# Kernel optimization log

Measured on AMD Instinct MI355X. Metric: run time of the kernel, lower is better.

Reference implementation:

```python
"""Hybrid streaming-encoder block: parallel head groups (Hymba-style) combining a
chunk-causal gMLP spatial-gating mixer and an S5 diagonal complex state-space mixer,
followed by a dense SwiGLU FFN; pre-RMSNorm sub-layers, plain residual adds, final RMSNorm.

Inputs:  x (BATCH, SEQ, D_MODEL) float32, plus per-layer parameters stacked on a leading DEPTH axis.
Output:  (BATCH, SEQ, D_MODEL).
"""
import math
import jax, jax.numpy as jnp
from jax import lax

D_MODEL = 2048
BATCH = 1
SEQ = 8192
DEPTH = 1

CHUNK = 64
MIX_WIDTH = D_MODEL
A_WIDTH = MIX_WIDTH // 2
A_HEADS = 8
A_HEAD_DIM = A_WIDTH // A_HEADS
GMLP_BLOCK = 128
B_WIDTH = MIX_WIDTH - A_WIDTH
S5_GROUP_CH = 16
S5_GROUPS = B_WIDTH // S5_GROUP_CH
S5_STATE = 64
IN_WIDTH = 2 * A_WIDTH + B_WIDTH
D_FF = int(math.ceil((8 * D_MODEL / 3) / 256) * 256)
EPS = 1e-6


def rmsnorm(x, g):
    xf = x.astype(jnp.float32)
    y = xf * lax.rsqrt(jnp.mean(xf * xf, axis=-1, keepdims=True) + EPS)
    return (y * g.astype(jnp.float32)).astype(x.dtype)


def layernorm(x, g, b):
    xf = x.astype(jnp.float32)
    mu = jnp.mean(xf, axis=-1, keepdims=True)
    xc = xf - mu
    var = jnp.mean(xc * xc, axis=-1, keepdims=True)
    y = xc * lax.rsqrt(var + EPS) * g.astype(jnp.float32) + b.astype(jnp.float32)
    return y.astype(x.dtype)


def spatial_gating(z_u, z_v, ln_g, ln_b, w_s, b_s):
    """gMLP spatial gating u * (W_s v + b), per head, over 128-position blocks.
    z_u, z_v: (B, L, A_WIDTH); w_s: (A_HEADS, 128, 128); b_s: (A_HEADS, 128).
    W_s is masked chunk-causally inside each block: position i reads j iff j//CHUNK <= i//CHUNK."""
    bsz, seq, _ = z_u.shape
    nb = seq // GMLP_BLOCK
    v = layernorm(z_v, ln_g, ln_b).reshape(bsz, nb, GMLP_BLOCK, A_HEADS, A_HEAD_DIM)
    chunk_id = jnp.arange(GMLP_BLOCK) // CHUNK
    mask = chunk_id[:, None] >= chunk_id[None, :]
    w = jnp.where(mask[None], w_s, 0.0)
    v = jnp.einsum('hij,bnjhc->bnihc', w, v) + jnp.transpose(b_s)[None, None, :, :, None]
    return z_u * v.reshape(bsz, seq, A_WIDTH)


def _complex_linear_combine(e1, e2):
    a1r, a1i, b1r, b1i = e1
    a2r, a2i, b2r, b2i = e2
    return (a1r * a2r - a1i * a2i,
            a1r * a2i + a1i * a2r,
            a2r * b1r - a2i * b1i + b2r,
            a2r * b1i + a2i * b1r + b2i)


def s5_mixer(u, lam_re, lam_im, log_dt, b_re, b_im, c_re, c_im, d, w_glu):
    """S5: per group of 16 channels a 64-dim complex diagonal state, ZOH discretisation,
    associative scan over positions, y = Re(C s) + D u, then GELU and a per-group GLU.
    u: (B, L, B_WIDTH); lam_*: (G, P); log_dt: (G,); b_*: (G, P, H); c_*: (G, H, P);
    d: (B_WIDTH,); w_glu: (G, H, H)."""
    f32 = jnp.float32
    bsz, seq, _ = u.shape
    uf = u.astype(f32).reshape(bsz, seq, S5_GROUPS, S5_GROUP_CH)
    dt = jnp.exp(log_dt.astype(f32))[:, None]
    lr = lam_re.astype(f32)
    li = lam_im.astype(f32)
    mag = jnp.exp(lr * dt)
    ab_r = mag * jnp.cos(li * dt)
    ab_i = mag * jnp.sin(li * dt)
    den = lr * lr + li * li
    nr = ab_r - 1.0
    ni = ab_i
    co_r = (nr * lr + ni * li) / den
    co_i = (ni * lr - nr * li) / den
    br = b_re.astype(f32)
    bi = b_im.astype(f32)
    bb_r = co_r[..., None] * br - co_i[..., None] * bi
    bb_i = co_r[..., None] * bi + co_i[..., None] * br
    bu_r = jnp.einsum('blgh,gph->blgp', uf, bb_r)
    bu_i = jnp.einsum('blgh,gph->blgp', uf, bb_i)
    a_r = jnp.broadcast_to(ab_r, bu_r.shape)
    a_i = jnp.broadcast_to(ab_i, bu_i.shape)
    _, _, s_r, s_i = lax.associative_scan(_complex_linear_combine, (a_r, a_i, bu_r, bu_i), axis=1)
    y = (jnp.einsum('blgp,ghp->blgh', s_r, c_re.astype(f32))
         - jnp.einsum('blgp,ghp->blgh', s_i, c_im.astype(f32))
         + d.astype(f32).reshape(S5_GROUPS, S5_GROUP_CH) * uf)
    y = jax.nn.gelu(y, approximate=False)
    y = y * jax.nn.sigmoid(jnp.einsum('blgh,ghk->blgk', y, w_glu.astype(f32)))
    return y.reshape(bsz, seq, B_WIDTH).astype(u.dtype)


def setup_inputs(seed: int = 0) -> dict:
    key = jax.random.key(seed)
    ks = jax.random.split(key, 25)
    f32 = jnp.float32

    def nrm(k, shape, scale):
        return jax.random.normal(k, shape, f32) * scale

    L = DEPTH
    n = jnp.arange(S5_STATE, dtype=f32)
    return {
        "x": nrm(ks[0], (BATCH, SEQ, D_MODEL), 1.0),
        "norm_mix_g": 1.0 + nrm(ks[1], (L, D_MODEL), 0.02),
        "w_in": nrm(ks[2], (L, D_MODEL, IN_WIDTH), D_MODEL ** -0.5),
        "a_ln_g": 1.0 + nrm(ks[3], (L, A_WIDTH), 0.02),
        "a_ln_b": nrm(ks[4], (L, A_WIDTH), 0.02),
        "a_w_s": nrm(ks[5], (L, A_HEADS, GMLP_BLOCK, GMLP_BLOCK), GMLP_BLOCK ** -0.5),
        "a_b_s": 1.0 + nrm(ks[6], (L, A_HEADS, GMLP_BLOCK), 0.02),
        "s5_lambda_re": -0.5 + nrm(ks[7], (L, S5_GROUPS, S5_STATE), 0.01),
        "s5_lambda_im": jnp.pi * n + nrm(ks[8], (L, S5_GROUPS, S5_STATE), 0.01),
        "s5_log_dt": jax.random.uniform(ks[9], (L, S5_GROUPS), f32, math.log(1e-3), math.log(1e-1)),
        "s5_b_re": nrm(ks[10], (L, S5_GROUPS, S5_STATE, S5_GROUP_CH), (2 * S5_GROUP_CH) ** -0.5),
        "s5_b_im": nrm(ks[11], (L, S5_GROUPS, S5_STATE, S5_GROUP_CH), (2 * S5_GROUP_CH) ** -0.5),
        "s5_c_re": nrm(ks[12], (L, S5_GROUPS, S5_GROUP_CH, S5_STATE), S5_STATE ** -0.5),
        "s5_c_im": nrm(ks[13], (L, S5_GROUPS, S5_GROUP_CH, S5_STATE), S5_STATE ** -0.5),
        "s5_d": nrm(ks[14], (L, B_WIDTH), 1.0),
        "s5_w_glu": nrm(ks[15], (L, S5_GROUPS, S5_GROUP_CH, S5_GROUP_CH), S5_GROUP_CH ** -0.5),
        "out_norm_a_g": 1.0 + nrm(ks[16], (L, A_WIDTH), 0.02),
        "out_norm_b_g": 1.0 + nrm(ks[17], (L, B_WIDTH), 0.02),
        "w_out": nrm(ks[18], (L, MIX_WIDTH, D_MODEL), MIX_WIDTH ** -0.5),
        "norm_ffn_g": 1.0 + nrm(ks[19], (L, D_MODEL), 0.02),
        "w_gate": nrm(ks[20], (L, D_MODEL, D_FF), D_MODEL ** -0.5),
        "w_up": nrm(ks[21], (L, D_MODEL, D_FF), D_MODEL ** -0.5),
        "w_down": nrm(ks[22], (L, D_FF, D_MODEL), D_FF ** -0.5),
        "final_norm_g": 1.0 + nrm(ks[23], (D_MODEL,), 0.02),
    }


def reference(x, norm_mix_g, w_in, a_ln_g, a_ln_b, a_w_s, a_b_s, s5_lambda_re, s5_lambda_im,
              s5_log_dt, s5_b_re, s5_b_im, s5_c_re, s5_c_im, s5_d, s5_w_glu, out_norm_a_g,
              out_norm_b_g, w_out, norm_ffn_g, w_gate, w_up, w_down, final_norm_g):
    for l in range(DEPTH):
        h = jnp.einsum('bsd,de->bse', rmsnorm(x, norm_mix_g[l]), w_in[l])
        z = jax.nn.gelu(h[..., :2 * A_WIDTH], approximate=False)
        y_a = spatial_gating(z[..., :A_WIDTH], z[..., A_WIDTH:], a_ln_g[l], a_ln_b[l],
                             a_w_s[l], a_b_s[l])
        y_b = s5_mixer(h[..., 2 * A_WIDTH:], s5_lambda_re[l], s5_lambda_im[l], s5_log_dt[l],
                       s5_b_re[l], s5_b_im[l], s5_c_re[l], s5_c_im[l], s5_d[l],
                       s5_w_glu[l])
        mix = jnp.concatenate([rmsnorm(y_a, out_norm_a_g[l]),
                               rmsnorm(y_b, out_norm_b_g[l])], axis=-1)
        x = x + jnp.einsum('bse,ed->bsd', mix, w_out[l])
        hn = rmsnorm(x, norm_ffn_g[l])
        g = jnp.einsum('bsd,df->bsf', hn, w_gate[l])
        up = jnp.einsum('bsd,df->bsf', hn, w_up[l])
        x = x + jnp.einsum('bsf,fd->bsd', jax.nn.silu(g) * up, w_down[l])
    return rmsnorm(x, final_norm_g)
```

## Files before the change

### kernel.hip

```cpp
#include <hip/hip_runtime.h>
#include <cstdio>
#include <cstdint>
#include <cmath>
namespace pg8 {
#define PG8_LAS __attribute__((address_space(3)))
typedef unsigned short bf16_t;
typedef short bf16x8 __attribute__((ext_vector_type(8)));
typedef float f32x4 __attribute__((ext_vector_type(4)));
typedef unsigned u32x4 __attribute__((ext_vector_type(4)));
constexpr int BM = 256, BK = 64, HALF = 128, HTB = HALF * BK * 2  , STAGE_BYTES = 8 * HTB, NXCD = 8, WGM = 8;

__host__ __device__ __forceinline__ int lds_byte(int r, int c) { const int st = (r >> 4) * 2 + (c >> 5), rr = r & 15, cc = c & 31, ob = rr * 64 + cc * 2; return st * 1024 + (ob ^ (((ob >> 9) & 1) << 5)); }
__host__ __device__ __forceinline__ void stage_rc(int b, int& R, int& C) { const int st = b / 1024, sb = b % 1024, swz = sb ^ (((sb >> 9) & 1) << 5); R = (st >> 1) * 16 + swz / 64; C = (st & 1) * 32 + (swz % 64) / 2; }
__host__ __device__ __forceinline__ int perm32(int rho) { const int n = rho >> 4, i = rho & 15; return 8 * (i >> 2) + 4 * n + (i & 3); }

struct Unit { int pm, pn; };
struct Gemm { const bf16_t* A; const bf16_t* Bt; int M, N, K; };

struct StaticOrder {
    int nM, nN, nwg, G, c;
    __host__ __device__ void init(int M, int N, int G_, int c_) { nM = M / BM; nN = N / BM; nwg = nM * nN; G = G_; c = c_; }
    __host__ __device__ bool next(int i, Unit& u) const {
        const long L = (long)i * G + c; if (L >= nwg) return false;
        int wgid = (int)L; { const int q = nwg / NXCD, r = nwg % NXCD, xcd = wgid % NXCD, off = wgid / NXCD; wgid = (xcd < r ? xcd * (q + 1) : r * (q + 1) + (xcd - r) * q) + off; }
// ... 111 lines not shown
                const f32x4 s0 = *(const f32x4*)(X1ST + (size_t)row * 8), s1 = *(const f32x4*)(X1ST + (size_t)row * 8 + 4);
                const float r = __builtin_amdgcn_rsqf((((s0[0] + s0[1]) + (s0[2] + s0[3])) + ((s1[0] + s1[1]) + (s1[2] + s1[3]))) * (1.0f / P_DM) + P_EPS);
                float hv[8];
#pragma unroll
                for (int n = 0; n < 2; ++n)
#pragma unroll
                    for (int j = 0; j < 4; ++j) { const float g = acc[ai][0][m][n][j] * r, up = acc[ai][1][m][n][j] * r;
                        const float e = __builtin_amdgcn_exp2f(g * (-1.4426950408889634f)); hv[n * 4 + j] = g * __builtin_amdgcn_rcpf(1.0f + e) * up; }
                u32x4 w; w.x = cvt_pk_bf16(hv[0], hv[1]); w.y = cvt_pk_bf16(hv[2], hv[3]); w.z = cvt_pk_bf16(hv[4], hv[5]); w.w = cvt_pk_bf16(hv[6], hv[7]);
                *(u32x4*)(H + (size_t)row * P_DFF + col0) = w; }
    }
};

struct EpiDown {
    static constexpr bool PERM = false, AFTER_DRAIN = true, MIDK = false;
    float* out; float* X2ST;
    __device__ __forceinline__ void fused(f32x4 (&acc)[2][2][4][2], const Unit& u, int wr, int wc, int fr, int fq, PG8_LAS unsigned char* lds, int wid, int lane) const {
        PG8_LAS float* P = (PG8_LAS float*)lds;
        const int col0 = u.pn * BM + wc * 32 + 4 * fq;
#pragma unroll
        for (int ai = 0; ai < 2; ++ai)
#pragma unroll
            for (int m = 0; m < 4; ++m) { const int r = ai * HALF + wr * 64 + m * 16 + fr; const size_t off = (size_t)(u.pm * BM + r) * P_DM + col0; float q = 0.f;
#pragma unroll
                for (int bj = 0; bj < 2; ++bj)
#pragma unroll
                    for (int n = 0; n < 2; ++n) { const f32x4 xv = *(const f32x4*)(out + off + bj * HALF + n * 16); const f32x4 o = xv + acc[ai][bj][m][n];
                        *(f32x4*)(out + off + bj * HALF + n * 16) = o; q += (o[0] * o[0] + o[1] * o[1]) + (o[2] * o[2] + o[3] * o[3]); }
                q += __shfl_xor(q, 16); q += __shfl_xor(q, 32);
                if (fq == 0) P[r * 4 + wc] = q;
                if (m & 1) asm volatile("" ::: "memory"); }
        asm volatile("s_waitcnt lgkmcnt(0)" ::: "memory"); __builtin_amdgcn_s_barrier(); asm volatile("" ::: "memory");
        const int t = wid * 64 + lane;
        if (t < 256) X2ST[(size_t)(u.pm * BM + t) * 8 + u.pn] = (P[t * 4 + 0] + P[t * 4 + 1]) + (P[t * 4 + 2] + P[t * 4 + 3]);
    }
};

struct S5Order {
    int G, c;
    __device__ bool next(int i, Unit& u) const { const int L = i * G + c; if (L >= 128) return false; u.pm = L; u.pn = L >> 1; return true; }
    __device__ __forceinline__ void a_ready(const Unit&) const {}
    __device__ __forceinline__ void done(const Unit&) const {}
};
typedef short bf16x4 __attribute__((ext_vector_type(4)));
struct EpiS5 {
    static constexpr bool PERM = false, AFTER_DRAIN = true, MIDK = false;
    const bf16_t* AS; const float* dvec; const float* wglu; bf16_t* MIX; float* YBST;
    __device__ __forceinline__ void fused(f32x4 (&acc)[2][2][4][2], const Unit& u, int wr, int wc, int fr, int fq, PG8_LAS unsigned char* lds, int wid, int lane) const {
        const int g = u.pn; const int chunk0 = (u.pm & 1) * 256 + wr * 64 + fr;
        bf16x4 wf; { const float* wp = wglu + (size_t)(g * 16 + 4 * fq) * 16 + fr;
            const unsigned a = cvtpk_s(wp[0], wp[16]), b = cvtpk_s(wp[32], wp[48]); wf = __builtin_bit_cast(bf16x4, (u32x2){a, b}); }
        const f32x4 dv = *(const f32x4*)(dvec + g * 16 + 4 * fq);
#pragma unroll
        for (int ai = 0; ai < 2; ++ai)
#pragma unroll
            for (int m = 0; m < 4; ++m) { const int chunk = chunk0 + ai * HALF + m * 16; const bf16_t* arow = AS + (size_t)(g * P_NCHUNK + chunk) * P_ASK + 4 * fq;
#pragma unroll
                for (int bj = 0; bj < 2; ++bj)
#pragma unroll
                    for (int n = 0; n < 2; ++n) { const int t = 8 * bj + 2 * wc + n; const int pos = chunk * 16 + t;
                        const u32x2 uw = *(const u32x2*)(arow + t * 16);
                        f32x4 y = acc[ai][bj][m][n];
                        y[0] += dv[0] * __builtin_bit_cast(float, uw.x << 16); y[1] += dv[1] * __builtin_bit_cast(float, uw.x & 0xffff0000u);
                        y[2] += dv[2] * __builtin_bit_cast(float, uw.y << 16); y[3] += dv[3] * __builtin_bit_cast(float, uw.y & 0xffff0000u);
                        const f32x2 ya = gelu_pk((f32x2){y[0], y[1]}), yb = gelu_pk((f32x2){y[2], y[3]});
                        const bf16x4 yf = __builtin_bit_cast(bf16x4, (u32x2){cvtpk_s(ya.x, ya.y), cvtpk_s(yb.x, yb.y)});
                        const f32x4 z = __builtin_amdgcn_mfma_f32_16x16x16bf16_1k(wf, yf, (f32x4){0.f, 0.f, 0.f, 0.f}, 0, 0, 0);
                        f32x4 o;
                        o[0] = ya.x * __builtin_amdgcn_rcpf(1.0f + __builtin_amdgcn_exp2f(z[0] * (-1.4426950408889634f)));
                        o[1] = ya.y * __builtin_amdgcn_rcpf(1.0f + __builtin_amdgcn_exp2f(z[1] * (-1.4426950408889634f)));
                        o[2] = yb.x * __builtin_amdgcn_rcpf(1.0f + __builtin_amdgcn_exp2f(z[2] * (-1.4426950408889634f)));
                        o[3] = yb.y * __builtin_amdgcn_rcpf(1.0f + __builtin_amdgcn_exp2f(z[3] * (-1.4426950408889634f)));
                        u32x2 w; w.x = cvt_pk_bf16(o[0], o[1]); w.y = cvt_pk_bf16(o[2], o[3]);
                        *(u32x2*)(MIX + (size_t)pos * P_DM + P_AW + g * 16 + 4 * fq) = w;
                        float q = (o[0] * o[0] + o[1] * o[1]) + (o[2] * o[2] + o[3] * o[3]);
                        q += __shfl_xor(q, 16); q += __shfl_xor(q, 32);
                        if (fq == 0) YBST[(size_t)pos * 64 + g] = q; }
                asm volatile("" ::: "memory"); }
    }
};
template <class Epi, class Sched, bool ALIGN_EPI = false, bool SP2 = false>
__device__ __forceinline__ void gemm_phase(PG8_LAS unsigned char* lds, const Gemm g, const Sched& S, const Epi& E) {
    const int tid = threadIdx.x, wid = __builtin_amdgcn_readfirstlane(tid >> 6), lane = tid & 63, wr = wid >> 2, wc = wid & 3, fr = lane & 15, fq = lane >> 4;
    const int K = g.K, nt = K / BK;
    unsigned voffA[2], voffB[2];
#pragma unroll
    for (int i = 0; i < 2; ++i) { int R, C; stage_rc(tid * 16 + i * 8192, R, C); const int Rb = Epi::PERM ? ((R & ~31) + perm32(R & 31)) : R;
        voffA[i] = (unsigned)(R * K + C) * 2u; voffB[i] = (unsigned)(Rb * K + C) * 2u; }
    const size_t kstep = (size_t)(BK * 2);
    const size_t hstep = (size_t)HALF * K * 2;
    const size_t tstep = 2 * hstep;
    const unsigned ldsw = (unsigned)wid * 1024u;
    const int aoff = lds_byte(wr * 64 + fr, fq * 8), boff = lds_byte(wc * 32 + fr, fq * 8);
#define PG8_SA(b, h) (((b) * 2 + (h)) * HTB)
#define PG8_SB(b, h) ((4 + (b) * 2 + (h)) * HTB)
#define PG8_STAGE(bufoff, gbase, voff) do { _Pragma("unroll") for (int _i = 0; _i < 2; ++_i) \
        __builtin_amdgcn_global_load_lds((const unsigned*)((const char*)(gbase) + (voff)[_i]), (PG8_LAS unsigned*)(lds + (bufoff) + ldsw + _i * 8192), 16, 0, 0); } while (0)
#define PG8_LDA(dst, b, h) do { _Pragma("unroll") for (int m = 0; m < 4; ++m) _Pragma("unroll") for (int k = 0; k < 2; ++k) dst[m][k] = *(const PG8_LAS bf16x8*)(lds + PG8_SA(b, h) + aoff + m * 2048 + k * 1024); } while (0)
#define PG8_LDB(dst, b, h) do { _Pragma("unroll") for (int n = 0; n < 2; ++n) _Pragma("unroll") for (int k = 0; k < 2; ++k) dst[n][k] = *(const PG8_LAS bf16x8*)(lds + PG8_SB(b, h) + boff + n * 2048 + k * 1024); } while (0)
#define PG8_MMA(ai, bj, At, Bt) do { __builtin_amdgcn_s_setprio(1); _Pragma("unroll") for (int m = 0; m < 4; ++m) _Pragma("unroll") for (int n = 0; n < 2; ++n) _Pragma("unroll") for (int k = 0; k < 2; ++k) \
        acc[ai][bj][m][n] = __builtin_amdgcn_mfma_f32_16x16x32_bf16(Bt[n][k], At[m][k], acc[ai][bj][m][n], 0, 0, 0); __builtin_amdgcn_s_setprio(0); } while (0)
#define PG8_WAIT_V(n) asm volatile("s_waitcnt vmcnt(" #n ")" ::: "memory")
#define PG8_WAIT_L(n) asm volatile("s_waitcnt lgkmcnt(" #n ")" ::: "memory")
#define PG8_BAR __builtin_amdgcn_s_barrier()
#define PG8_SCHED __builtin_amdgcn_sched_barrier(0)
    Unit cur, nxt; int ui = 0;
    if (!S.next(0, cur)) return;
    f32x4 acc[2][2][4][2];
#pragma unroll
    for (int a = 0; a < 2; ++a)
#pragma unroll
        for (int b = 0; b < 2; ++b)
#pragma unroll
            for (int m = 0; m < 4; ++m)
#pragma unroll
                for (int n = 0; n < 2; ++n) acc[a][b][m][n] = (f32x4){0.f, 0.f, 0.f, 0.f};
    bf16x8 At[4][2], B0[2][2], B1[2][2];
    const char* cA = (const char*)g.A + (size_t)cur.pm * tstep; const char* cB = (const char*)g.Bt + (size_t)cur.pn * tstep;
    S.a_ready(cur);
    if constexpr (SP2) {
        PG8_STAGE(PG8_SB(0, 0), cB, voffB); PG8_STAGE(PG8_SB(0, 1), cB + hstep, voffB); PG8_STAGE(PG8_SA(0, 0), cA, voffA); PG8_STAGE(PG8_SA(0, 1), cA + hstep, voffA);
        if (wr == 1) PG8_BAR;
        PG8_WAIT_V(2); PG8_BAR;
        PG8_STAGE(PG8_SB(1, 0), cB + kstep, voffB); PG8_STAGE(PG8_SA(1, 0), cA + kstep, voffA); PG8_STAGE(PG8_SB(1, 1), cB + hstep + kstep, voffB);
        PG8_WAIT_V(6); PG8_BAR;
    } else {
        PG8_STAGE(PG8_SB(0, 0), cB, voffB); PG8_STAGE(PG8_SA(0, 0), cA, voffA); PG8_STAGE(PG8_SB(0, 1), cB + hstep, voffB); PG8_STAGE(PG8_SA(0, 1), cA + hstep, voffA);
        if (wr == 1) PG8_BAR;
        PG8_WAIT_V(4); PG8_BAR;
        PG8_STAGE(PG8_SB(1, 0), cB + kstep, voffB); PG8_STAGE(PG8_SA(1, 0), cA + kstep, voffA); PG8_STAGE(PG8_SB(1, 1), cB + hstep + kstep, voffB);
        PG8_WAIT_V(6); PG8_BAR;
// ... 126 lines not shown
    volatile LAS unsigned* st;
};

__device__ __forceinline__ XcdBarrier xcd_barrier_post(unsigned* bar, volatile LAS unsigned* st) {
    XcdBarrier b; b.bar = bar; b.x = xb_xcc_id(); b.st = st;
    if (threadIdx.x == 0) (void)xb_add(&bar[XB_XCNT(b.x)], 1u);
    return b;
}
__device__ __forceinline__ void xcd_barrier_complete(unsigned* bar, unsigned x, unsigned& nloc, unsigned& nx) {
    const unsigned G = gridDim.x * gridDim.y * gridDim.z;
    unsigned sum, cnt, mine, sp = 0u;
    for (;;) {
        sum = 0u; cnt = 0u; mine = 0u;
#pragma unroll
        for (unsigned j = 0; j < 16; ++j) { const unsigned c = xb_ld(&bar[XB_XCNT(j)]); sum += c; cnt += (c > 0u) ? 1u : 0u; mine = (j == x) ? c : mine; }
        if (sum == G) break;
        __builtin_amdgcn_s_sleep(1);
        if ((++sp & 255u) == 0u) { if (xb_ld(&bar[XB_TMO])) break; if (sp > XB_SPIN_CAP) { atomicAdd(&bar[XB_TMO], 1u); break; } }
    }
    nloc = mine > 0u ? mine : 1u; nx = cnt > 0u ? cnt : 1u;
}

__device__ __forceinline__ void xcd_barrier(const XcdBarrier& b) {
    asm volatile("s_waitcnt vmcnt(0)" ::: "memory");
    __syncthreads();
    if (threadIdx.x == 0) {
        unsigned* bar = b.bar;
        __builtin_amdgcn_s_waitcnt(0);
        unsigned nloc = b.st[0], nx = b.st[1];
        if (nloc == 0u) { xcd_barrier_complete(bar, b.x, nloc, nx); b.st[0] = nloc; b.st[1] = nx; }
        const unsigned old = xb_add(&bar[XB_XSUB(b.x)], 1u);
        const unsigned gen = old / nloc;
        if (old + 1u == (gen + 1u) * nloc) {
            __builtin_amdgcn_fence(__ATOMIC_RELEASE, "agent");
            asm volatile("s_waitcnt vmcnt(0)" ::: "memory");
            const unsigned og = xb_add(&bar[XB_TOP], 1u);
            const unsigned tg = og / nx;
            if (og + 1u == (tg + 1u) * nx) xb_add(&bar[XB_TOPGEN], 1u);
            else XB_SPIN(xb_ld(&bar[XB_TOPGEN]) == tg, bar);
            __builtin_amdgcn_fence(__ATOMIC_ACQUIRE, "agent");
            xb_add(&bar[XB_XGEN(b.x)], 1u);
            asm volatile("s_waitcnt vmcnt(0)" ::: "memory");
        } else {
            XB_SPIN(xb_ld(&bar[XB_XGEN(b.x)]) == gen, bar);
            __builtin_amdgcn_fence(__ATOMIC_ACQUIRE, "agent");
            asm volatile("s_waitcnt vmcnt(0)" ::: "memory");
        }
    }
    __syncthreads();
}

constexpr int CW_BAR = 4096;

struct Args { const float* in[24]; float* out; unsigned char* ws; int ph_lo, ph_hi; };

__device__ __forceinline__ void p0_transpose_item(const float* W, int K, int N, bf16_t* WT, int mode, const float* sc0, const float* sc1, int ksplit, LAS float* scr, int item, int lane) {
    const int nblk = N / 32, kb = item / nblk, nb = item % nblk, k0 = 64 * kb, n0 = 32 * nb;
#pragma unroll 8
    for (int i = 0; i < 32; ++i) { const int kk = 2 * i + (lane >> 5); scr[kk * 33 + (lane & 31)] = W[(size_t)(k0 + kk) * N + n0 + (lane & 31)]; }
    const int c = lane & 7;
    f32x4 sa = (f32x4){1.f, 1.f, 1.f, 1.f}, sb = sa;
    if (sc0) { const float* sp = (k0 < ksplit) ? (sc0 + k0) : (sc1 + (k0 - ksplit)); sa = *(const f32x4*)(sp + 8 * c); sb = *(const f32x4*)(sp + 8 * c + 4); }
    LDS_WAIT(); asm volatile("" ::: "memory");
#pragma unroll
    for (int j = 0; j < 4; ++j) { const int n = (lane >> 3) + 8 * j; const LAS float* s = scr + (8 * c) * 33 + n;
        u32x4 o; o.x = pk2(s[0 * 33] * sa[0], s[1 * 33] * sa[1]); o.y = pk2(s[2 * 33] * sa[2], s[3 * 33] * sa[3]); o.z = pk2(s[4 * 33] * sb[0], s[5 * 33] * sb[1]); o.w = pk2(s[6 * 33] * sb[2], s[7 * 33] * sb[3]);
        const int ng = n0 + n; const int row = (mode == 0) ? ng : (256 * (ng >> 7) + 128 * (mode - 1) + (ng & 127));
        *(u32x4*)(WT + (size_t)row * K + k0 + 8 * c) = o; }
    LDS_WAIT(); asm volatile("" ::: "memory");
}


__device__ __forceinline__ void cpowk(float lr, float li, float dt, int k, float& re, float& im) {
    const float mag = expf(lr * dt * (float)k), ang = li * dt * (float)k; re = mag * cosf(ang); im = mag * sinf(ang);
}
__device__ __forceinline__ void s5_co(float lr, float li, float dt, float& cor, float& coi) {
    float ar, ai; cpowk(lr, li, dt, 1, ar, ai);
    const float den = lr * lr + li * li, nr = ar - 1.0f, ni = ai; cor = (nr * lr + ni * li) / den; coi = (ni * lr - nr * li) / den;
}
struct S5P { const float *lam_re, *lam_im, *log_dt, *b_re, *b_im, *c_re, *c_im; };
__device__ __forceinline__ void p0_s5_kitem(const S5P& P, bf16_t* MQ, int g, int k, int lane) {
    const float dt = expf(P.log_dt[g]);
    float wr, wi; { const float lr = P.lam_re[g * 64 + lane], li = P.lam_im[g * 64 + lane]; float ar, ai, cor, coi; cpowk(lr, li, dt, k, ar, ai); s5_co(lr, li, dt, cor, coi); wr = ar * cor - ai * coi; wi = ar * coi + ai * cor; }
    const int kout = lane >> 2, h4 = (lane & 3) * 4;
    f32x4 acc = (f32x4){0.f, 0.f, 0.f, 0.f};
    for (int p = 0; p < 64; ++p) {
        const float pr = __shfl(wr, p), pi = __shfl(wi, p);
        const f32x4 br = *(const f32x4*)(P.b_re + (size_t)(g * 64 + p) * 16 + h4), bi = *(const f32x4*)(P.b_im + (size_t)(g * 64 + p) * 16 + h4);
        const float cr = P.c_re[(size_t)(g * 16 + kout) * 64 + p], ci = P.c_im[(size_t)(g * 16 + kout) * 64 + p];
        const f32x4 Wr = br * pr - bi * pi, Wi = bi * pr + br * pi;
        acc += Wr * cr - Wi * ci;
    }
    u32x2 w; w.x = pk2(acc[0], acc[1]); w.y = pk2(acc[2], acc[3]);
    bf16_t* base = MQ + (size_t)g * 256 * ASK;
    for (int tau = 0; tau + k < 16; ++tau) { const int t = tau + k;
        *(u32x2*)(base + (size_t)(t * 16 + kout) * ASK + tau * 16 + h4) = w;
        if (k > 0) *(u32x2*)(base + (size_t)(tau * 16 + kout) * ASK + t * 16 + h4) = (u32x2){0u, 0u}; }
}
__device__ __forceinline__ void p0_s5_qitem(const S5P& P, bf16_t* MQ, int g, int t, int lane) {
    const float dt = expf(P.log_dt[g]); const float lr = P.lam_re[g * 64 + lane], li = P.lam_im[g * 64 + lane];
    float ar, ai; cpowk(lr, li, dt, t + 1, ar, ai);
    bf16_t* base = MQ + ((size_t)g * 256 + t * 16) * ASK + 256 + lane;
#pragma unroll 4
    for (int kout = 0; kout < 16; ++kout) { const float cr = P.c_re[(size_t)(g * 16 + kout) * 64 + lane], ci = P.c_im[(size_t)(g * 16 + kout) * 64 + lane];
        base[(size_t)kout * ASK] = (bf16_t)f2bf(cr * ar - ci * ai); base[(size_t)kout * ASK + 64] = (bf16_t)f2bf(-(cr * ai + ci * ar)); }
}
__device__ __forceinline__ void p0_s5_pitem(const S5P& P, bf16_t* PT, float* A16, int g, int tau, int lane) {
// ... 37 lines not shown

    if (IN(0)) {
        LAS float* scr = (LAS float*)(lds + wave * 16384);
        const int gw = vcu * NWAVES + wave, NGW = G * NWAVES;
        constexpr int I_IN = (DM / 64) * (INW / 32), I_OUT = (DM / 64) * (DM / 32), I_G = (DM / 64) * (DFF / 32), I_D = (DFF / 64) * (DM / 32);
        constexpr int NITEMS = I_IN + I_OUT + 2 * I_G + I_D;
        for (int it = gw; it < NITEMS; it += NGW) {
            int r = it;
            if (r < I_IN) { p0_transpose_item(args.in[2], DM, INW, Win_t, 0, args.in[1], args.in[1], DM, scr, r, lane); continue; } r -= I_IN;
            if (r < I_OUT) { p0_transpose_item(args.in[18], DM, DM, Wout_t, 0, args.in[16], args.in[17], AW, scr, r, lane); continue; } r -= I_OUT;
            if (r < I_G) { p0_transpose_item(args.in[20], DM, DFF, Wgu_t, 1, args.in[19], args.in[19], DM, scr, r, lane); continue; } r -= I_G;
            if (r < I_G) { p0_transpose_item(args.in[21], DM, DFF, Wgu_t, 2, args.in[19], args.in[19], DM, scr, r, lane); continue; } r -= I_G;
            p0_transpose_item(args.in[22], DFF, DM, Wd_t, 0, nullptr, nullptr, 0, scr, r, lane);
        }
        for (int m = gw; m < SEQ; m += NGW) {
            const f32x4* xr = (const f32x4*)(x + (size_t)m * DM) + lane;
            f32x4 v[8]; float s = 0.f;
#pragma unroll
            for (int j = 0; j < 8; ++j) { v[j] = xr[64 * j]; s += (v[j].x * v[j].x + v[j].y * v[j].y) + (v[j].z * v[j].z + v[j].w * v[j].w); }
            const float r = 1.0f / sqrtf(wave_sum(s) * (1.0f / DM) + EPS);
            unsigned long long* o8 = (unsigned long long*)(XN + (size_t)m * DM) + lane;
#pragma unroll
            for (int j = 0; j < 8; ++j) o8[64 * j] = (unsigned long long)pk2(v[j].x * r, v[j].y * r) | ((unsigned long long)pk2(v[j].z * r, v[j].w * r) << 32);
        }

        {
            const S5P SP{args.in[7], args.in[8], args.in[9], args.in[10], args.in[11], args.in[12], args.in[13]};
            for (int it = gw; it < 3 * 1024 + 64; it += NGW) {
                if (it < 1024) p0_s5_kitem(SP, MQ, it >> 4, it & 15, lane);
                else if (it < 2048) p0_s5_qitem(SP, MQ, (it - 1024) >> 4, it & 15, lane);
                else if (it < 3072) p0_s5_pitem(SP, PT, A16, (it - 2048) >> 4, it & 15, lane);
                else { const int b = it - 3072; const float* wsrc = args.in[5] + (size_t)b * 2048;
                    for (int e = lane; e < 2048; e += 64) { const int i = ((b & 7) * 16) + (e >> 7), j = e & 127; WM[(size_t)b * 2048 + e] = (bf16_t)(((j >> 6) <= (i >> 6)) ? f2bf(wsrc[e]) : 0u); } }
            }
        }
    }

    SEAM(0);

    if (IN(1)) {
        pg8::Gemm g{XN, Win_t, SEQ, INW, DM}; pg8::StaticOrder S; S.init(SEQ, INW, G, bx);
        pg8::EpiIn E{Ub, Vb, AS, LNST};
        pg8::gemm_phase<pg8::EpiIn, pg8::StaticOrder, true, true>(lds, g, S, E);
    }


    SEAM(1);

    if (IN(2)) {
        typedef short bf16x8 __attribute__((ext_vector_type(8)));
        const float* lng = args.in[3]; const float* lnb = args.in[4]; const float* bsp = args.in[6];
        LAS bf16_t* vT = (LAS bf16_t*)lds;
        const int fr = lane & 15, fq = lane >> 4;
        for (int item = bx; item < 512; item += G) {
            const int n = item >> 3, h = item & 7;
            {
                const int p = tid >> 2, cq = tid & 3; const int row = n * 128 + p;
                float s = 0.f, ss = 0.f;
#pragma unroll
                for (int i = 0; i < 8; ++i) { const f32x4 t4 = *(const f32x4*)(LNST + (size_t)row * 32 + i * 4); s += t4[0] + t4[2]; ss += t4[1] + t4[3]; }
                const float mean = s * (1.0f / AW); const float rstd = 1.0f / sqrtf(ss * (1.0f / AW) - mean * mean + EPS);
#pragma unroll
                for (int c8 = 0; c8 < 4; ++c8) { const int cl = cq * 32 + c8 * 8; const int ch = h * 128 + cl;
                    const u32x4 vw = *(const u32x4*)(Vb + (size_t)row * AW + ch);
                    const f32x4 g0 = *(const f32x4*)(lng + ch), g1 = *(const f32x4*)(lng + ch + 4), b0 = *(const f32x4*)(lnb + ch), b1 = *(const f32x4*)(lnb + ch + 4);
                    float vv[8]; vv[0] = __builtin_bit_cast(float, vw.x << 16); vv[1] = __builtin_bit_cast(float, vw.x & 0xffff0000u); vv[2] = __builtin_bit_cast(float, vw.y << 16); vv[3] = __builtin_bit_cast(float, vw.y & 0xffff0000u);
                    vv[4] = __builtin_bit_cast(float, vw.z << 16); vv[5] = __builtin_bit_cast(float, vw.z & 0xffff0000u); vv[6] = __builtin_bit_cast(float, vw.w << 16); vv[7] = __builtin_bit_cast(float, vw.w & 0xffff0000u);
#pragma unroll
                    for (int e = 0; e < 8; ++e) { const float gg = e < 4 ? g0[e] : g1[e - 4], bb = e < 4 ? b0[e] : b1[e - 4];
                        vT[(cl + e) * 136 + p] = (bf16_t)f2bf((vv[e] - mean) * rstd * gg + bb); } }
            }
            __syncthreads();
            {
                f32x4 acc[8];
#pragma unroll
                for (int nt = 0; nt < 8; ++nt) acc[nt] = (f32x4){0.f, 0.f, 0.f, 0.f};
                const int nk = (wave < 4) ? 2 : 4;
                const bf16_t* wrow = WM + ((size_t)h * 128 + wave * 16 + fr) * 128 + 8 * fq;
                for (int kk = 0; kk < nk; ++kk) {
                    const bf16x8 bfr = *(const bf16x8*)(wrow + 32 * kk);
#pragma unroll
                    for (int nt = 0; nt < 8; ++nt) { const bf16x8 afr = *(const LAS bf16x8*)(vT + (16 * nt + fr) * 136 + 32 * kk + 8 * fq);
                        acc[nt] = __builtin_amdgcn_mfma_f32_16x16x32_bf16(afr, bfr, acc[nt], 0, 0, 0); }
                }
                const int pos = n * 128 + wave * 16 + fr; const float bsv = bsp[h * 128 + wave * 16 + fr]; float q = 0.f;
#pragma unroll
                for (int nt = 0; nt < 8; ++nt) { const int c0 = h * 128 + 16 * nt + 4 * fq;
                    const u32x2 uw = *(const u32x2*)(Ub + (size_t)pos * AW + c0);
                    const float y0 = __builtin_bit_cast(float, uw.x << 16) * (acc[nt][0] + bsv), y1 = __builtin_bit_cast(float, uw.x & 0xffff0000u) * (acc[nt][1] + bsv);
                    const float y2 = __builtin_bit_cast(float, uw.y << 16) * (acc[nt][2] + bsv), y3 = __builtin_bit_cast(float, uw.y & 0xffff0000u) * (acc[nt][3] + bsv);
                    u32x2 w; w.x = pg8::cvt_pk_bf16(y0, y1); w.y = pg8::cvt_pk_bf16(y2, y3);
                    *(u32x2*)(MIX + (size_t)pos * DM + c0) = w; q += (y0 * y0 + y1 * y1) + (y2 * y2 + y3 * y3); }
                q += __shfl_xor(q, 16); q += __shfl_xor(q, 32);
                if (fq == 0) YAST[(size_t)pos * 8 + h] = q;
            }
            __syncthreads();
        }
        const int gw = vcu * NWAVES + wave, NGW = G * NWAVES;
        for (int it = gw; it < 1024; it += NGW) {
            const int g = it >> 4, c0 = (it & 15) * 32;
            f32x4 acc[2][8];
#pragma unroll
            for (int mt = 0; mt < 2; ++mt)
#pragma unroll
                for (int nt = 0; nt < 8; ++nt) acc[mt][nt] = (f32x4){0.f, 0.f, 0.f, 0.f};
            const bf16_t* ap = AS + (size_t)(g * NCHUNK + c0 + fr) * ASK + 8 * fq; const bf16_t* bp = PT + (size_t)(g * 128 + fr) * 256 + 8 * fq;
#pragma unroll 2
            for (int ks = 0; ks < 8; ++ks) {
                const bf16x8 a0 = *(const bf16x8*)(ap + 32 * ks), a1 = *(const bf16x8*)(ap + (size_t)16 * ASK + 32 * ks);
#pragma unroll
                for (int nt = 0; nt < 8; ++nt) { const bf16x8 b = *(const bf16x8*)(bp + (size_t)(16 * nt) * 256 + 32 * ks);
                    acc[0][nt] = __builtin_amdgcn_mfma_f32_16x16x32_bf16(a0, b, acc[0][nt], 0, 0, 0); acc[1][nt] = __builtin_amdgcn_mfma_f32_16x16x32_bf16(a1, b, acc[1][nt], 0, 0, 0); }
            }
#pragma unroll
            for (int mt = 0; mt < 2; ++mt)
#pragma unroll
                for (int nt = 0; nt < 8; ++nt)
#pragma unroll
                    for (int r = 0; r < 4; ++r) Eb[(size_t)(g * NCHUNK + c0 + 16 * mt + 4 * fq + r) * 128 + 16 * nt + fr] = acc[mt][nt][r];
        }
    }

    SEAM(2);

    if (IN(3)) {
        if (wave == 0 && bx < NG) {
            const int g = bx; const float a16r = A16[(g * 64 + lane) * 2], a16i = A16[(g * 64 + lane) * 2 + 1];
            float sr = 0.f, si = 0.f;
            for (int c0 = 0; c0 < NCHUNK; c0 += 8) {
                float er[8], ei[8];
#pragma unroll
                for (int i = 0; i < 8; ++i) { er[i] = Eb[(size_t)(g * NCHUNK + c0 + i) * 128 + lane]; ei[i] = Eb[(size_t)(g * NCHUNK + c0 + i) * 128 + 64 + lane]; }
#pragma unroll
                for (int i = 0; i < 8; ++i) { bf16_t* sp = AS + (size_t)(g * NCHUNK + c0 + i) * ASK + 256 + lane;
                    sp[0] = (bf16_t)f2bf(sr); sp[64] = (bf16_t)f2bf(si);
                    const float nr = a16r * sr - a16i * si + er[i], ni = a16r * si + a16i * sr + ei[i]; sr = nr; si = ni; }
            }
        }
    }

    SEAM(3);

    if (IN(4)) {
        pg8::Gemm g{AS, MQ, NG * NCHUNK, 256, ASK}; pg8::S5Order S{G, bx};
        pg8::EpiS5 E{AS, args.in[14], args.in[15], MIX, YBST};
        pg8::gemm_phase<pg8::EpiS5, pg8::S5Order, false, true>(lds, g, S, E);
    }

    SEAM(4);

    if (IN(5)) {
        pg8::StaticOrder S; S.init(SEQ, DM, G, bx); pg8::Unit u0;
        if (S.next(0, u0) && tid < 256) {
            const int row = u0.pm * 256 + tid; float sa = 0.f, sb = 0.f;
            { const f32x4 a0 = *(const f32x4*)(YAST + (size_t)row * 8), a1 = *(const f32x4*)(YAST + (size_t)row * 8 + 4); sa = ((a0[0] + a0[1]) + (a0[2] + a0[3])) + ((a1[0] + a1[1]) + (a1[2] + a1[3])); }
#pragma unroll 4
            for (int i = 0; i < 16; ++i) { const f32x4 b4 = *(const f32x4*)(YBST + (size_t)row * 64 + i * 4); sb += (b4[0] + b4[1]) + (b4[2] + b4[3]); }
            const float ra = 1.0f / sqrtf(sa * (1.0f / AW) + EPS), rb = 1.0f / sqrtf(sb * (1.0f / BW) + EPS);
            ((LAS float*)(lds + pg8::XT_RHO))[tid] = ra / rb; ((LAS float*)(lds + pg8::XT_RB))[tid] = rb;
        }
        __syncthreads();
        pg8::Gemm g{MIX, Wout_t, SEQ, DM, DM};
        pg8::EpiOut E{x, out, XN  , X1ST};
        pg8::gemm_phase<pg8::EpiOut, pg8::StaticOrder, false, true>(lds, g, S, E);
    }

    SEAM(5);

    if (IN(6)) {
        pg8::Gemm g{XN, Wgu_t, SEQ, 2 * DFF, DM}; pg8::StaticOrder S; S.init(SEQ, 2 * DFF, G, bx);
        pg8::EpiGU E{Hb, X1ST};
        pg8::gemm_phase<pg8::EpiGU, pg8::StaticOrder, true, true>(lds, g, S, E);
    }

    SEAM(6);

    if (IN(7)) {
        pg8::Gemm g{Hb, Wd_t, SEQ, DM, DFF}; pg8::StaticOrder S; S.init(SEQ, DM, G, bx);
        pg8::EpiDown E{out, X2ST};
        pg8::gemm_phase<pg8::EpiDown, pg8::StaticOrder, false, true>(lds, g, S, E);
    }

    SEAM(7);

    if (IN(8)) {
        const int gw = vcu * NWAVES + wave, NGW = G * NWAVES; const float* gf = args.in[23];
        for (int m = gw; m < SEQ; m += NGW) {
            const f32x4 s0 = *(const f32x4*)(X2ST + (size_t)m * 8), s1 = *(const f32x4*)(X2ST + (size_t)m * 8 + 4);
            const float r = 1.0f / sqrtf((((s0[0] + s0[1]) + (s0[2] + s0[3])) + ((s1[0] + s1[1]) + (s1[2] + s1[3]))) * (1.0f / DM) + EPS);
            f32x4* xr = (f32x4*)(out + (size_t)m * DM) + lane; const f32x4* gr = (const f32x4*)gf + lane;
#pragma unroll
            for (int j = 0; j < 8; ++j) { f32x4 v = xr[64 * j]; const f32x4 gg = gr[64 * j]; xr[64 * j] = v * r * gg; }
        }
    }
#undef IN
}

extern "C" void kernel_launch(void* const* d_in, const int* in_sizes, int n_in, void* d_out, int out_size, void* d_ws, size_t ws_size, hipStream_t stream) {
    static int grid = 0;
    if (grid == 0) {
        if (n_in != 24 || in_sizes[0] != SEQ * DM || out_size != SEQ * DM || ws_size < WS_END) { fprintf(stderr, "kernel_launch: unexpected shapes (n_in %d, in0 %d, out %d, ws %zu)\n", n_in, n_in > 0 ? in_sizes[0] : -1, out_size, ws_size); grid = -1; return; }
        int dev = 0, cus = 0;
        if (hipGetDevice(&dev) != hipSuccess || hipDeviceGetAttribute(&cus, hipDeviceAttributeMultiprocessorCount, dev) != hipSuccess) { grid = -1; return; }
        if (hipFuncSetAttribute((const void*)mk_fwd, hipFuncAttributeMaxDynamicSharedMemorySize, LDS_BYTES) != hipSuccess) { fprintf(stderr, "kernel_launch: hipFuncSetAttribute failed\n"); grid = -1; return; }
        (void)hipGetLastError();
        grid = cus;
    }
    if (grid < 0) return;
    Args a{};
    for (int i = 0; i < 24; ++i) a.in[i] = (const float*)d_in[i];
    a.out = (float*)d_out; a.ws = (unsigned char*)d_ws;
    auto run = [&](int lo, int hi) { a.ph_lo = lo; a.ph_hi = hi; hipLaunchKernelGGL(mk_fwd, dim3(grid), dim3(NWAVES * 64), LDS_BYTES, stream, a); };
#ifndef MK_N_LAUNCHES
#define MK_N_LAUNCHES 1
#endif
#if MK_N_LAUNCHES == 1
    if (hipMemsetAsync((char*)d_ws + WS_CTL, 0, 32768, stream) != hipSuccess) { fprintf(stderr, "kernel_launch: hipMemsetAsync failed\n"); return; }
    run(0, 9);
#else
    for (int p = 0; p < 9; ++p) run(p, p + 1);
#endif
}
```

Measured before the change: 904.3 us.

## Fuse S5 chunk-state GEMM, scan and output GEMM per group into one phase

```diff
diff --git a/kernel.hip b/kernel.hip
--- a/kernel.hip
+++ b/kernel.hip
@@ -187,17 +187,25 @@
             const unsigned a = cvtpk_s(wp[0], wp[16]), b = cvtpk_s(wp[32], wp[48]); wf = __builtin_bit_cast(bf16x4, (u32x2){a, b}); }
         const f32x4 dv = *(const f32x4*)(dvec + g * 16 + 4 * fq);
 #pragma unroll
-        for (int ai = 0; ai < 2; ++ai)
-#pragma unroll
-            for (int m = 0; m < 4; ++m) { const int chunk = chunk0 + ai * HALF + m * 16; const bf16_t* arow = AS + (size_t)(g * P_NCHUNK + chunk) * P_ASK + 4 * fq;
+        for (int ai = 0; ai < 2; ++ai) {
+            u32x2 uw[4][2][2];
+#pragma unroll
+            for (int m = 0; m < 4; ++m) { const bf16_t* arow = AS + (size_t)(g * P_NCHUNK + chunk0 + ai * HALF + m * 16) * P_ASK + 4 * fq;
 #pragma unroll
                 for (int bj = 0; bj < 2; ++bj)
 #pragma unroll
+                    for (int n = 0; n < 2; ++n) uw[m][bj][n] = *(const u32x2*)(arow + (8 * bj + 2 * wc + n) * 16); }
+            asm volatile("" ::: "memory");
+#pragma unroll
+            for (int m = 0; m < 4; ++m) { const int chunk = chunk0 + ai * HALF + m * 16;
+#pragma unroll
+                for (int bj = 0; bj < 2; ++bj)
+#pragma unroll
                     for (int n = 0; n < 2; ++n) { const int t = 8 * bj + 2 * wc + n; const int pos = chunk * 16 + t;
-                        const u32x2 uw = *(const u32x2*)(arow + t * 16);
+                        const u32x2 w2 = uw[m][bj][n];
                         f32x4 y = acc[ai][bj][m][n];
-                        y[0] += dv[0] * __builtin_bit_cast(float, uw.x << 16); y[1] += dv[1] * __builtin_bit_cast(float, uw.x & 0xffff0000u);
-                        y[2] += dv[2] * __builtin_bit_cast(float, uw.y << 16); y[3] += dv[3] * __builtin_bit_cast(float, uw.y & 0xffff0000u);
+                        y[0] += dv[0] * __builtin_bit_cast(float, w2.x << 16); y[1] += dv[1] * __builtin_bit_cast(float, w2.x & 0xffff0000u);
+                        y[2] += dv[2] * __builtin_bit_cast(float, w2.y << 16); y[3] += dv[3] * __builtin_bit_cast(float, w2.y & 0xffff0000u);
                         const f32x2 ya = gelu_pk((f32x2){y[0], y[1]}), yb = gelu_pk((f32x2){y[2], y[3]});
                         const bf16x4 yf = __builtin_bit_cast(bf16x4, (u32x2){cvtpk_s(ya.x, ya.y), cvtpk_s(yb.x, yb.y)});
                         const f32x4 z = __builtin_amdgcn_mfma_f32_16x16x16bf16_1k(wf, yf, (f32x4){0.f, 0.f, 0.f, 0.f}, 0, 0, 0);
@@ -210,8 +218,8 @@
                         *(u32x2*)(MIX + (size_t)pos * P_DM + P_AW + g * 16 + 4 * fq) = w;
                         float q = (o[0] * o[0] + o[1] * o[1]) + (o[2] * o[2] + o[3] * o[3]);
                         q += __shfl_xor(q, 16); q += __shfl_xor(q, 32);
-                        if (fq == 0) YBST[(size_t)pos * 64 + g] = q; }
-                asm volatile("" ::: "memory"); }
+                        if (fq == 0) YBST[(size_t)pos * 64 + g] = q; } }
+            asm volatile("" ::: "memory"); }
     }
 };
 template <class Epi, class Sched, bool ALIGN_EPI = false, bool SP2 = false>
@@ -444,7 +452,7 @@
 
 constexpr int CW_BAR = 4096;
 
-struct Args { const float* in[24]; float* out; unsigned char* ws; int ph_lo, ph_hi; };
+struct Args { const float* in[24]; float* out; unsigned char* ws; int ph_lo, ph_hi, sub, pad; };
 
 __device__ __forceinline__ void p0_transpose_item(const float* W, int K, int N, bf16_t* WT, int mode, const float* sc0, const float* sc1, int ksplit, LAS float* scr, int item, int lane) {
     const int nblk = N / 32, kb = item / nblk, nb = item % nblk, k0 = 64 * kb, n0 = 32 * nb;
@@ -588,7 +596,9 @@
         const float* lng = args.in[3]; const float* lnb = args.in[4]; const float* bsp = args.in[6];
         LAS bf16_t* vT = (LAS bf16_t*)lds;
         const int fr = lane & 15, fq = lane >> 4;
-        for (int item = bx; item < 512; item += G) {
+        const bool split = (G > 128);
+        const int sp0 = split ? (bx >= 128 ? bx - 128 : 512) : bx, spstep = split ? (G - 128) : G;
+        for (int item = (args.sub == 2 ? 512 : sp0); item < 512; item += spstep) {
             const int n = item >> 3, h = item & 7;
             {
                 const int p = tid >> 2, cq = tid & 3; const int row = n * 128 + p;
@@ -632,58 +642,81 @@
             }
             __syncthreads();
         }
-        const int gw = vcu * NWAVES + wave, NGW = G * NWAVES;
-        for (int it = gw; it < 1024; it += NGW) {
-            const int g = it >> 4, c0 = (it & 15) * 32;
-            f32x4 acc[2][8];
-#pragma unroll
-            for (int mt = 0; mt < 2; ++mt)
-#pragma unroll
-                for (int nt = 0; nt < 8; ++nt) acc[mt][nt] = (f32x4){0.f, 0.f, 0.f, 0.f};
-            const bf16_t* ap = AS + (size_t)(g * NCHUNK + c0 + fr) * ASK + 8 * fq; const bf16_t* bp = PT + (size_t)(g * 128 + fr) * 256 + 8 * fq;
-#pragma unroll 2
-            for (int ks = 0; ks < 8; ++ks) {
-                const bf16x8 a0 = *(const bf16x8*)(ap + 32 * ks), a1 = *(const bf16x8*)(ap + (size_t)16 * ASK + 32 * ks);
-#pragma unroll
-                for (int nt = 0; nt < 8; ++nt) { const bf16x8 b = *(const bf16x8*)(bp + (size_t)(16 * nt) * 256 + 32 * ks);
-                    acc[0][nt] = __builtin_amdgcn_mfma_f32_16x16x32_bf16(a0, b, acc[0][nt], 0, 0, 0); acc[1][nt] = __builtin_amdgcn_mfma_f32_16x16x32_bf16(a1, b, acc[1][nt], 0, 0, 0); }
+        for (int L = (args.sub == 1 ? 128 : bx); L < 128; L += G) {
+            const int g = L >> 1, half = L & 1;
+            float* Ep = (float*)(ws + WS_XN) + (size_t)L * (NCHUNK * 128);
+            {
+                const int row = tid >> 2, qtr = tid & 3;
+                const u32x4* src = (const u32x4*)(PT + (size_t)(g * 128 + row) * 256 + qtr * 64);
+                u32x4 t8[8];
+#pragma unroll
+                for (int i = 0; i < 8; ++i) t8[i] = src[i];
+                LAS u32x4* dst = (LAS u32x4*)(lds + row * 528 + qtr * 128);
+#pragma unroll
+                for (int i = 0; i < 8; ++i) dst[i] = t8[i];
             }
-#pragma unroll
-            for (int mt = 0; mt < 2; ++mt)
-#pragma unroll
-                for (int nt = 0; nt < 8; ++nt)
-#pragma unroll
-                    for (int r = 0; r < 4; ++r) Eb[(size_t)(g * NCHUNK + c0 + 16 * mt + 4 * fq + r) * 128 + 16 * nt + fr] = acc[mt][nt][r];
-        }
-    }
-
-    SEAM(2);
-
-    if (IN(3)) {
-        if (wave == 0 && bx < NG) {
-            const int g = bx; const float a16r = A16[(g * 64 + lane) * 2], a16i = A16[(g * 64 + lane) * 2 + 1];
-            float sr = 0.f, si = 0.f;
-            for (int c0 = 0; c0 < NCHUNK; c0 += 8) {
-                float er[8], ei[8];
-#pragma unroll
-                for (int i = 0; i < 8; ++i) { er[i] = Eb[(size_t)(g * NCHUNK + c0 + i) * 128 + lane]; ei[i] = Eb[(size_t)(g * NCHUNK + c0 + i) * 128 + 64 + lane]; }
-#pragma unroll
-                for (int i = 0; i < 8; ++i) { bf16_t* sp = AS + (size_t)(g * NCHUNK + c0 + i) * ASK + 256 + lane;
-                    sp[0] = (bf16_t)f2bf(sr); sp[64] = (bf16_t)f2bf(si);
-                    const float nr = a16r * sr - a16i * si + er[i], ni = a16r * si + a16i * sr + ei[i]; sr = nr; si = ni; }
+            __syncthreads();
+            for (int sl = wave; sl < 16; sl += NWAVES) {
+                const int c0 = sl * 32;
+                f32x4 acc[2][8];
+#pragma unroll
+                for (int mt = 0; mt < 2; ++mt)
+#pragma unroll
+                    for (int nt = 0; nt < 8; ++nt) acc[mt][nt] = (f32x4){0.f, 0.f, 0.f, 0.f};
+                const bf16_t* ap = AS + (size_t)(g * NCHUNK + c0 + fr) * ASK + 8 * fq;
+                bf16x8 af[2][8];
+#pragma unroll
+                for (int ks = 0; ks < 8; ++ks) { af[0][ks] = *(const bf16x8*)(ap + 32 * ks); af[1][ks] = *(const bf16x8*)(ap + (size_t)16 * ASK + 32 * ks); }
+                const LAS unsigned char* bl = lds + fr * 528 + fq * 16;
+#pragma unroll
+                for (int ks = 0; ks < 8; ++ks) {
+#pragma unroll
+                    for (int nt = 0; nt < 8; ++nt) { const bf16x8 bb = *(const LAS bf16x8*)(bl + nt * (16 * 528) + ks * 64);
+                        acc[0][nt] = __builtin_amdgcn_mfma_f32_16x16x32_bf16(af[0][ks], bb, acc[0][nt], 0, 0, 0); acc[1][nt] = __builtin_amdgcn_mfma_f32_16x16x32_bf16(af[1][ks], bb, acc[1][nt], 0, 0, 0); }
+                    __builtin_amdgcn_sched_barrier(0);
+                }
+#pragma unroll
+                for (int mt = 0; mt < 2; ++mt)
+#pragma unroll
+                    for (int nt = 0; nt < 8; ++nt)
+#pragma unroll
+                        for (int r = 0; r < 4; ++r) Ep[(size_t)(c0 + 16 * mt + 4 * fq + r) * 128 + 16 * nt + fr] = acc[mt][nt][r];
             }
-        }
-    }
-
-    SEAM(3);
-
-    if (IN(4)) {
-        pg8::Gemm g{AS, MQ, NG * NCHUNK, 256, ASK}; pg8::S5Order S{G, bx};
-        pg8::EpiS5 E{AS, args.in[14], args.in[15], MIX, YBST};
-        pg8::gemm_phase<pg8::EpiS5, pg8::S5Order, false, true>(lds, g, S, E);
-    }
-
-    SEAM(4);
+            asm volatile("s_waitcnt vmcnt(0)" ::: "memory"); __syncthreads();
+            {
+                const float a16r = A16[(g * 64 + lane) * 2], a16i = A16[(g * 64 + lane) * 2 + 1];
+                float er[64], ei[64];
+                const float* eb = Ep + (size_t)(wave * 64) * 128 + lane;
+#pragma unroll
+                for (int i = 0; i < 64; ++i) { er[i] = __hip_atomic_load(eb + (size_t)i * 128, __ATOMIC_RELAXED, __HIP_MEMORY_SCOPE_AGENT); ei[i] = __hip_atomic_load(eb + (size_t)i * 128 + 64, __ATOMIC_RELAXED, __HIP_MEMORY_SCOPE_AGENT); }
+                float sr = 0.f, si = 0.f;
+#pragma unroll
+                for (int i = 0; i < 64; ++i) { const float nr = a16r * sr - a16i * si + er[i], ni = a16r * si + a16i * sr + ei[i]; sr = nr; si = ni; }
+                LAS float* XCH = (LAS float*)(lds + 131072 + 8192);
+                XCH[(wave * 64 + lane) * 2] = sr; XCH[(wave * 64 + lane) * 2 + 1] = si;
+                float pr = a16r, pi = a16i;
+#pragma unroll
+                for (int q = 0; q < 6; ++q) { const float nr = pr * pr - pi * pi, ni = 2.0f * pr * pi; pr = nr; pi = ni; }
+                __syncthreads();
+                float cr = 0.f, ci = 0.f;
+                for (int w2 = 0; w2 < wave; ++w2) { const float xr = XCH[(w2 * 64 + lane) * 2], xi = XCH[(w2 * 64 + lane) * 2 + 1]; const float nr = pr * cr - pi * ci + xr, ni = pr * ci + pi * cr + xi; cr = nr; ci = ni; }
+                if ((wave >> 2) == half) {
+                    bf16_t* sp = AS + (size_t)(g * NCHUNK + wave * 64) * ASK + 256 + lane;
+#pragma unroll
+                    for (int i = 0; i < 64; ++i) { sp[(size_t)i * ASK] = (bf16_t)f2bf(cr); sp[(size_t)i * ASK + 64] = (bf16_t)f2bf(ci);
+                        const float nr = a16r * cr - a16i * ci + er[i], ni = a16r * ci + a16i * cr + ei[i]; cr = nr; ci = ni; }
+                }
+            }
+            asm volatile("s_waitcnt vmcnt(0)" ::: "memory"); __syncthreads();
+            {
+                pg8::Gemm gm{AS, MQ, NG * NCHUNK, 256, ASK}; pg8::S5Order S{1 << 30, L};
+                pg8::EpiS5 E{AS, args.in[14], args.in[15], MIX, YBST};
+                pg8::gemm_phase<pg8::EpiS5, pg8::S5Order, false, true>(lds, gm, S, E);
+            }
+            __syncthreads();
+        }
+    }
+    do { if (IN(2) && IN(5)) xcd_barrier(bar); } while (0);
 
     if (IN(5)) {
         pg8::StaticOrder S; S.init(SEQ, DM, G, bx); pg8::Unit u0;
@@ -753,6 +786,9 @@
 #if MK_N_LAUNCHES == 1
     if (hipMemsetAsync((char*)d_ws + WS_CTL, 0, 32768, stream) != hipSuccess) { fprintf(stderr, "kernel_launch: hipMemsetAsync failed\n"); return; }
     run(0, 9);
+#ifdef PROBE_EXTRA
+    { const int ex[] = {PROBE_EXTRA}; for (int p : ex) { a.sub = p >> 8; run(p & 255, (p & 255) + 1); } a.sub = 0; }
+#endif
 #else
     for (int p = 0; p < 9; ++p) run(p, p + 1);
 #endif
```

New measurement: 845.7 us. -6.5%, faster.
